# Kernel optimization log

Measured on AMD Instinct MI355X. Metric: run time of the kernel, lower is better.

The kernel has to match this reference:

```python
"""Two-layer interleaved hybrid decoder trunk (post-norm DeepNorm residuals).

Layer i uses token mixer (i mod 2): 0 -> forgetting attention (FoX), 1 -> multi-scale retention (RetNet,
chunkwise-recurrent form). Every layer is followed by a hierarchical (top-1 group, top-2 expert) SwiGLU MoE,
then a Gemma-3n style per-layer input embedding is gated in.

Inputs:  x (BATCH, SEQ, D_MODEL) f32, p (DEPTH, BATCH, SEQ, 256) f32, positions (BATCH, SEQ) int32, weights.
Output:  (BATCH, SEQ, D_MODEL).
"""
import jax, jax.numpy as jnp
from jax import lax

D_MODEL = 1024
BATCH = 4
SEQ = 4096
DEPTH = 2

N_MIXERS = 2
PLE_DIM = 256
FOX_HEADS = 16
FOX_HEAD_DIM = D_MODEL // FOX_HEADS
FOX_BLOCK = 128
FOX_IN = 3 * D_MODEL + FOX_HEADS
RET_HEADS = 4
RET_KEY_DIM = D_MODEL // RET_HEADS
RET_VAL_DIM = 2 * D_MODEL // RET_HEADS
RET_CHUNK = 128
RET_IN = 2 * D_MODEL + 2 * (2 * D_MODEL)
ROPE_BASE = 10000.0
N_GROUPS = 4
EXPERTS_PER_GROUP = 4
N_EXPERTS = N_GROUPS * EXPERTS_PER_GROUP
D_EXPERT = 512
TOP_K_IN_GROUP = 2
DEEPNORM_ALPHA = (2.0 * DEPTH) ** 0.25
DEEPNORM_BETA = (8.0 * DEPTH) ** -0.25
LN_EPS = 1e-5
N_FOX_LAYERS = (DEPTH + 1) // 2
N_RET_LAYERS = DEPTH // 2


def layer_norm(x, g, b):
    xf = x.astype(jnp.float32)
    mu = jnp.mean(xf, axis=-1, keepdims=True)
    var = jnp.mean(jnp.square(xf - mu), axis=-1, keepdims=True)
    y = (xf - mu) * lax.rsqrt(var + LN_EPS)
    return (y * g.astype(jnp.float32) + b.astype(jnp.float32)).astype(x.dtype)


def fox_attention(x, w_in, b_f, w_out):
    """Causal softmax attention with cumulative log-forget-gate bias, swept over 128-query blocks."""
    B, S, _ = x.shape
    H, dh = FOX_HEADS, FOX_HEAD_DIM
    proj = x @ w_in
    q, k, v, f = jnp.split(proj, [D_MODEL, 2 * D_MODEL, 3 * D_MODEL], axis=-1)
    q = q.reshape(B, S, H, dh).transpose(0, 2, 1, 3)
    k = k.reshape(B, S, H, dh).transpose(0, 2, 1, 3)
    v = v.reshape(B, S, H, dh).transpose(0, 2, 1, 3)
    log_f = jax.nn.log_sigmoid((f + b_f).astype(jnp.float32))
    c = jnp.cumsum(log_f, axis=1).transpose(0, 2, 1)
    nb = S // FOX_BLOCK
    q_blocks = q.reshape(B, H, nb, FOX_BLOCK, dh).transpose(2, 0, 1, 3, 4)
    c_blocks = c.reshape(B, H, nb, FOX_BLOCK).transpose(2, 0, 1, 3)
    key_pos = jnp.arange(S)
    scale = FOX_HEAD_DIM ** -0.5

    def one_block(args):
        qb, cb, blk = args
        q_pos = blk * FOX_BLOCK + jnp.arange(FOX_BLOCK)
        s = jnp.einsum('bhqd,bhkd->bhqk', qb, k).astype(jnp.float32) * scale
        s = s + (cb[..., :, None] - c[:, :, None, :])
        s = jnp.where(key_pos[None, :] <= q_pos[:, None], s, -jnp.inf)
        pr = jax.nn.softmax(s, axis=-1).astype(v.dtype)
        return jnp.einsum('bhqk,bhkd->bhqd', pr, v)

    o = lax.map(one_block, (q_blocks, c_blocks, jnp.arange(nb)))
    o = o.transpose(1, 0, 3, 2, 4).reshape(B, S, D_MODEL)
    return o @ w_out


def rotary(x, positions):
    """x: (B,S,H,d); positions: (B,S)."""
    d = x.shape[-1]
    half = d // 2
    inv_freq = ROPE_BASE ** (-jnp.arange(0, d, 2, dtype=jnp.float32) / d)
    ang = positions.astype(jnp.float32)[..., None] * inv_freq
    cos = jnp.cos(ang)[:, :, None, :].astype(x.dtype)
    sin = jnp.sin(ang)[:, :, None, :].astype(x.dtype)
    x1, x2 = x[..., :half], x[..., half:]
    return jnp.concatenate([x1 * cos - x2 * sin, x2 * cos + x1 * sin], axis=-1)


def retention(x, positions, w_in, w_out):
    """Multi-scale retention, chunkwise recurrent: intra-chunk decay-masked parallel + inter-chunk state."""
    B, S, _ = x.shape
    H, dk, dv, C = RET_HEADS, RET_KEY_DIM, RET_VAL_DIM, RET_CHUNK
    nc = S // C
    proj = x @ w_in
    q, k, v, g = jnp.split(proj, [D_MODEL, 2 * D_MODEL, 4 * D_MODEL], axis=-1)
    q = rotary(q.reshape(B, S, H, dk), positions)
    k = rotary(k.reshape(B, S, H, dk), positions) * (dk ** -0.5)
    v = v.reshape(B, S, H, dv)

    def to_chunks(t, d):
        return t.reshape(B, nc, C, H, d).transpose(1, 0, 3, 2, 4).astype(jnp.float32)

    qc, kc, vc = to_chunks(q, dk), to_chunks(k, dk), to_chunks(v, dv)
    log_gamma = jnp.log(1.0 - 2.0 ** (-5.0 - jnp.arange(H, dtype=jnp.float32)))
    idx = jnp.arange(C, dtype=jnp.float32)
    diff = idx[:, None] - idx[None, :]
    decay_intra = jnp.where(diff >= 0, jnp.exp(jnp.maximum(diff, 0.0)[None] * log_gamma[:, None, None]), 0.0)
    q_decay = jnp.exp((idx + 1.0)[None, :] * log_gamma[:, None])
    k_decay = jnp.exp((C - 1.0 - idx)[None, :] * log_gamma[:, None])
    chunk_decay = jnp.exp(C * log_gamma)

    def step(state, inp):
        qi, ki, vi = inp
        scores = jnp.einsum('bhid,bhjd->bhij', qi, ki) * decay_intra[None]
        o = jnp.einsum('bhij,bhje->bhie', scores, vi)
        o = o + jnp.einsum('bhid,bhde->bhie', qi * q_decay[None, :, :, None], state)
        new_state = state * chunk_decay[None, :, None, None] + jnp.einsum(
            'bhjd,bhje->bhde', ki * k_decay[None, :, :, None], vi)
        return new_state, o

    state0 = jnp.zeros((B, H, dk, dv), jnp.float32)
    _, o = lax.scan(step, state0, (qc, kc, vc))
    o = o.transpose(1, 0, 3, 2, 4).reshape(B, S, H, dv)
    mu = jnp.mean(o, axis=-1, keepdims=True)
    var = jnp.mean(jnp.square(o - mu), axis=-1, keepdims=True)
    o = ((o - mu) * lax.rsqrt(var + LN_EPS)).reshape(B, S, 2 * D_MODEL).astype(x.dtype)
    return (jax.nn.silu(g) * o) @ w_out


def hierarchical_moe(x, w_group, b_group, w_router, b_router, w_gate, w_up, w_down):
    """Top-1 group (weighted by its softmax prob) then top-2 experts within the group (renormalised)."""
    B, S, _ = x.shape
    xt = x.reshape(B * S, D_MODEL)
    xf = xt.astype(jnp.float32)
    pg = jax.nn.softmax(xf @ w_group.astype(jnp.float32) + b_group.astype(jnp.float32), axis=-1)
    g_val, g_idx = lax.top_k(pg, 1)
    el = (xf @ w_router.astype(jnp.float32) + b_router.astype(jnp.float32)).reshape(-1, N_GROUPS, EXPERTS_PER_GROUP)
    el = jnp.take_along_axis(el, g_idx[:, :, None], axis=1)[:, 0]
    pe = jax.nn.softmax(el, axis=-1)
    e_val, e_idx = lax.top_k(pe, TOP_K_IN_GROUP)
    e_val = e_val / jnp.sum(e_val, axis=-1, keepdims=True)
    weights = g_val * e_val
    expert_ids = g_idx * EXPERTS_PER_GROUP + e_idx
    combine = jnp.sum(jax.nn.one_hot(expert_ids, N_EXPERTS, dtype=jnp.float32) * weights[..., None], axis=1)
    combine = combine.astype(xt.dtype)
    y = jnp.zeros_like(xt)
    for e in range(N_EXPERTS):
        h = jax.nn.silu(xt @ w_gate[e]) * (xt @ w_up[e])
        y = y + combine[:, e:e + 1] * (h @ w_down[e])
    return y.reshape(B, S, D_MODEL)


def setup_inputs(seed: int = 0) -> dict:
    key = jax.random.key(seed)
    ks = jax.random.split(key, 24)
    nrm = jax.random.normal
    D = D_MODEL
    beta = DEEPNORM_BETA
    x = nrm(ks[0], (BATCH, SEQ, D), jnp.float32)
    p = nrm(ks[1], (DEPTH, BATCH, SEQ, PLE_DIM), jnp.float32)
    positions = jnp.broadcast_to(jnp.arange(SEQ, dtype=jnp.int32)[None, :], (BATCH, SEQ))
    fox_w_in = nrm(ks[2], (N_FOX_LAYERS, D, FOX_IN), jnp.float32) * D ** -0.5
    fox_w_in = fox_w_in.at[:, :, 2 * D:3 * D].multiply(beta)
    fox_b_f = jax.random.uniform(ks[3], (N_FOX_LAYERS, FOX_HEADS), jnp.float32, 1.0, 5.0)
    fox_w_out = nrm(ks[4], (N_FOX_LAYERS, D, D), jnp.float32) * D ** -0.5 * beta
    ret_w_in = nrm(ks[5], (N_RET_LAYERS, D, RET_IN), jnp.float32) * D ** -0.5
    ret_w_in = ret_w_in.at[:, :, 2 * D:4 * D].multiply(beta)
    ret_w_out = nrm(ks[6], (N_RET_LAYERS, 2 * D, D), jnp.float32) * (2 * D) ** -0.5 * beta
    ln1_g = 1.0 + 0.05 * nrm(ks[7], (DEPTH, D), jnp.float32)
    ln1_b = 0.02 * nrm(ks[8], (DEPTH, D), jnp.float32)
    ln2_g = 1.0 + 0.05 * nrm(ks[9], (DEPTH, D), jnp.float32)
    ln2_b = 0.02 * nrm(ks[10], (DEPTH, D), jnp.float32)
    moe_w_group = nrm(ks[11], (DEPTH, D, N_GROUPS), jnp.float32) * D ** -0.5
    moe_b_group = 0.01 * nrm(ks[12], (DEPTH, N_GROUPS), jnp.float32)
    moe_w_router = nrm(ks[13], (DEPTH, D, N_EXPERTS), jnp.float32) * D ** -0.5
    moe_b_router = 0.01 * nrm(ks[14], (DEPTH, N_EXPERTS), jnp.float32)
    moe_w_gate = nrm(ks[15], (DEPTH, N_EXPERTS, D, D_EXPERT), jnp.float32) * D ** -0.5
    moe_w_up = nrm(ks[16], (DEPTH, N_EXPERTS, D, D_EXPERT), jnp.float32) * D ** -0.5 * beta
    moe_w_down = nrm(ks[17], (DEPTH, N_EXPERTS, D_EXPERT, D), jnp.float32) * D_EXPERT ** -0.5 * beta
    ple_w_proj = nrm(ks[18], (DEPTH, PLE_DIM, D), jnp.float32) * PLE_DIM ** -0.5
    ple_w_gate = nrm(ks[19], (DEPTH, D, D), jnp.float32) * D ** -0.5
    ple_b_gate = 0.02 * nrm(ks[20], (DEPTH, D), jnp.float32)
    return {"x": x, "p": p, "positions": positions,
            "fox_w_in": fox_w_in, "fox_b_f": fox_b_f, "fox_w_out": fox_w_out,
            "ret_w_in": ret_w_in, "ret_w_out": ret_w_out,
            "ln1_g": ln1_g, "ln1_b": ln1_b, "ln2_g": ln2_g, "ln2_b": ln2_b,
            "moe_w_group": moe_w_group, "moe_b_group": moe_b_group,
            "moe_w_router": moe_w_router, "moe_b_router": moe_b_router,
            "moe_w_gate": moe_w_gate, "moe_w_up": moe_w_up, "moe_w_down": moe_w_down,
            "ple_w_proj": ple_w_proj, "ple_w_gate": ple_w_gate, "ple_b_gate": ple_b_gate}


def reference(x, p, positions, fox_w_in, fox_b_f, fox_w_out, ret_w_in, ret_w_out,
              ln1_g, ln1_b, ln2_g, ln2_b, moe_w_group, moe_b_group, moe_w_router, moe_b_router,
              moe_w_gate, moe_w_up, moe_w_down, ple_w_proj, ple_w_gate, ple_b_gate):
    for i in range(DEPTH):
        j = i // N_MIXERS
        if i % N_MIXERS == 0:
            h = fox_attention(x, fox_w_in[j], fox_b_f[j], fox_w_out[j])
        else:
            h = retention(x, positions, ret_w_in[j], ret_w_out[j])
        x = layer_norm(DEEPNORM_ALPHA * x + h, ln1_g[i], ln1_b[i])
        m = hierarchical_moe(x, moe_w_group[i], moe_b_group[i], moe_w_router[i], moe_b_router[i],
                             moe_w_gate[i], moe_w_up[i], moe_w_down[i])
        x = layer_norm(DEEPNORM_ALPHA * x + m, ln2_g[i], ln2_b[i])
        gate = jax.nn.sigmoid(x @ ple_w_gate[i] + ple_b_gate[i])
        x = x + gate * (p[i] @ ple_w_proj[i])
    return x
```

## Files before the change

kernel.hip:

```cpp
#include <hip/hip_runtime.h>
#include <hip/hip_cooperative_groups.h>
#include <cstdio>
#include <cstdint>
namespace cg = cooperative_groups;

#ifndef MEGA
#define MEGA 1
#endif

typedef unsigned short u16;
using bf16x8 = __attribute__((ext_vector_type(8))) short;
using f32x4 = __attribute__((ext_vector_type(4))) float;
#define DEVI __device__ __forceinline__

constexpr int T = 16384, SEQ = 4096;
constexpr size_t MiB = 1ull << 20;
constexpr float ALPHA = 1.4142135623730951f;
constexpr float LN_EPS = 1e-5f;
constexpr int NPH = 23;
constexpr int LDS_BYTES = 100352;

constexpr size_t W0_QKV = 0, W0_OUT = 7 * MiB, W0_GU = 9 * MiB, W0_D = 41 * MiB, W0_PG = 57 * MiB, W0_PP = 59 * MiB;
constexpr size_t QKV0 = 60 * MiB, X1B0 = 60 * MiB, YBUF0 = 60 * MiB, HBUF0 = 124 * MiB, X2B0 = 124 * MiB;
constexpr size_t VR0 = 156 * MiB, PP0 = 220 * MiB, XB0 = 284 * MiB, O0 = 284 * MiB, X3B = 284 * MiB;
constexpr size_t PB = 316 * MiB, CS = 324 * MiB, LOGF = 340 * MiB, C8 = 341 * MiB, LISTS = 342 * MiB, TOKW = 343 * MiB;
constexpr size_t GNST = 343 * MiB + 512 * 1024, CNT = 344 * MiB;
constexpr size_t WRIN = 0, WROUT = 12 * MiB, Q1 = 16 * MiB, K1 = 48 * MiB, KTD = 80 * MiB, VT = 112 * MiB, O1 = 48 * MiB;
constexpr size_t KV = 176 * MiB, SP = 240 * MiB, W1_GU = 176 * MiB, W1_D = 208 * MiB, W1_PG = 224 * MiB, W1_PP = 226 * MiB;
constexpr size_t VR1 = 112 * MiB, PP1 = 240 * MiB, X1B1 = 16 * MiB, HBUF1 = 80 * MiB, YBUF1 = 0, X2B1 = 80 * MiB;

struct P {
  const float *x, *p; const int* pos;
  const float *fox_w_in, *fox_b_f, *fox_w_out, *ret_w_in, *ret_w_out, *ln1_g, *ln1_b, *ln2_g, *ln2_b;
  const float *w_group, *b_group, *w_router, *b_router, *w_gate, *w_up, *w_down, *ple_proj, *ple_gate, *ple_b;
  float* out; char* ws;
};

DEVI float bf2f(u16 b) { return __uint_as_float(((unsigned)b) << 16); }
DEVI u16 f2bf(float f) { unsigned u = __float_as_uint(f); u += 0x7FFFu + ((u >> 16) & 1u); return (u16)(u >> 16); }
DEVI unsigned pack2(float a, float b) { return (unsigned)f2bf(a) | ((unsigned)f2bf(b) << 16); }
DEVI float wsum(float v) {
#pragma unroll
  for (int o = 32; o >= 1; o >>= 1) v += __shfl_xor(v, o);
  return v;
}
DEVI float siluf(float v) { return v / (1.f + __expf(-v)); }
DEVI float logsig(float z) { return fminf(z, 0.f) - log1pf(__expf(-fabsf(z))); }

struct GemmLoad {
  const u16 *a0, *a1, *b0, *b1;
  const u16 *c0, *c1, *d0, *d1;
  int nt1, nt2;
};
DEVI void glds16(const u16* g, char* l) {
  __builtin_amdgcn_global_load_lds((const __attribute__((address_space(1))) void*)g, (__attribute__((address_space(3))) void*)l, 16, 0, 0);
}
template <class Epi>
DEVI void gemm_tile(const GemmLoad& L, int nt_max, char* lds, int tid, Epi&& epi) {
  const int wid = tid >> 6, lane = tid & 63, wr = wid >> 1, wc = wid & 1, fr = lane & 15, fq = lane >> 4;
  f32x4 acc[4][4];
#pragma unroll
  for (int m = 0; m < 4; ++m)
#pragma unroll
    for (int n = 0; n < 4; ++n) acc[m][n] = f32x4{0.f, 0.f, 0.f, 0.f};
  const int nt = L.nt1 + L.nt2;
  auto stage = [&](int t, int buf) {
    char* sa = lds + buf * 16384 + tid * 16; char* sb = sa + 8192;
    const u16 *pa0, *pa1, *pb0, *pb1;
    if (t < L.nt1) { pa0 = L.a0 + t * 32; pa1 = L.a1 + t * 32; pb0 = L.b0 + t * 32; pb1 = L.b1 + t * 32; }
    else { const int t2 = t - L.nt1; pa0 = L.c0 + t2 * 32; pa1 = L.c1 + t2 * 32; pb0 = L.d0 + t2 * 32; pb1 = L.d1 + t2 * 32; }
    glds16(pa0, sa); glds16(pa1, sa + 4096); glds16(pb0, sb); glds16(pb1, sb + 4096);
  };
  if (nt > 0) stage(0, 0);
  for (int t = 0; t < nt_max; ++t) {
    asm volatile("s_waitcnt vmcnt(0)" ::: "memory");
    __syncthreads();
    if (t + 1 < nt) stage(t + 1, (t + 1) & 1);
    if (t < nt) {
      const char* sa = lds + (t & 1) * 16384; const char* sb = sa + 8192;
      bf16x8 af[4], bfv[4];
#pragma unroll
      for (int m = 0; m < 4; ++m) af[m] = *reinterpret_cast<const bf16x8*>(sa + (wr * 64 + m * 16 + fr) * 64 + fq * 16);
#pragma unroll
      for (int n = 0; n < 4; ++n) bfv[n] = *reinterpret_cast<const bf16x8*>(sb + (wc * 64 + n * 16 + fr) * 64 + fq * 16);
#pragma unroll
      for (int m = 0; m < 4; ++m)
#pragma unroll
        for (int n = 0; n < 4; ++n) acc[m][n] = __builtin_amdgcn_mfma_f32_16x16x32_bf16(af[m], bfv[n], acc[m][n], 0, 0, 0);
    }
  }
  __syncthreads();
  epi(acc, wr, wc, fr, fq);
}
template <class TF>
DEVI void run_tiles(int ntiles, int vb, int nvb, TF&& f) {
  const int niter = (ntiles + nvb - 1) / nvb;
  for (int it = 0; it < niter; ++it) { const int tile = it * nvb + vb; const bool valid = tile < ntiles; f(valid ? tile : 0, valid); }
}
DEVI void set_seg1(GemmLoad& L, const u16* A, size_t lda, const u16* B, size_t ldb, int nt, int tid) {
  const int r = tid >> 2, kc = (tid & 3) * 8;
  L.a0 = A + (size_t)r * lda + kc; L.a1 = A + (size_t)(r + 64) * lda + kc;
  L.b0 = B + (size_t)r * ldb + kc; L.b1 = B + (size_t)(r + 64) * ldb + kc;
  L.c0 = L.a0; L.c1 = L.a1; L.d0 = L.b0; L.d1 = L.b1; L.nt1 = nt; L.nt2 = 0;
}

DEVI int rowmap(int mode, int n) {
  if (mode == 0) return n;
  if (mode == 1 || mode == 2) { const int tile = n >> 6, w = n & 63, wc = w >> 5, rr = w & 31; return tile * 128 + wc * 64 + (mode == 2 ? 32 : 0) + rr; }
  const int hh = n >> 8, ip = n & 255, comp = ip >> 7, i = ip & 127, th = i >> 6, w = i & 63, wc = w >> 5, rr = w & 31;
// ... 122 lines not shown
#define PAF(k) __builtin_bit_cast(bf16x8, pw##k)
#define VFR(i) (bf16x8){vlo[i][0], vlo[i][1], vlo[i][2], vlo[i][3], vhi[i][0], vhi[i][1], vhi[i][2], vhi[i][3]}
#define VRD(i) do { vlo[i] = vtr(vp_ + (((i) >> 2) * 4096 + ((i) & 3) * 1024)); vhi[i] = vtr(vp_ + (((i) >> 2) * 4096 + ((i) & 3) * 1024 + 512)); } while (0)
#define KRD(G, d0) do { if (G) { kload2(kf, kp0 + sl_next, d0); SBAR(); } } while (0)
#define GAPA(MF, a0, a1, a2, a3, W0, W1, PW) do { MF; sacc += a0; sacc += a1; sacc += a2; sacc += a3; W0; W1; PIN(PW); PIN(sacc); SBAR(); } while (0)
#define GAPB(MF, X, i) do { MF; X[i] = EX(X[i]); X[i + 1] = EX(X[i + 1]); X[i + 2] = EX(X[i + 2]); X[i + 3] = EX(X[i + 3]); PIN(X); SBAR(); } while (0)
#define STEP(C0, C1, P0, P1, t, MASK, GK, GV, GL) do { BIAS(C0, C1, t); SBAR(); \
    const lds_cptr vp_ = vp0 + sl_prev; \
    VRD(0); SBAR(); float sacc = P0[0] + P0[1]; \
                    GAPA(C0 = MFMA(kf[0], qr[0], C0), P0[2], P0[3], P0[4], P0[5],     pw0[0] = PKW(P0, 0),  pw0[1] = PKW(P0, 2),  pw0); \
    VRD(4); SBAR(); GAPA(C1 = MFMA(kf[1], qr[0], C1), P0[6], P0[7], P0[8], P0[9],     pw0[2] = PKW(P0, 4),  pw0[3] = PKW(P0, 6),  pw0); \
    VRD(1); SBAR(); GAPA(C0 = MFMA(kf[2], qr[1], C0),    P0[10], P0[11], P0[12], P0[13], pw1[0] = PKW(P0, 8),  pw1[1] = PKW(P0, 10), pw1); \
    VRD(5); SBAR(); GAPA(C1 = MFMA(kf[3], qr[1], C1),    P0[14], P0[15], P1[0], P1[1],   pw1[2] = PKW(P0, 12), pw1[3] = PKW(P0, 14), pw1); \
    VRD(2); SBAR(); GAPA(C0 = MFMA(kf[4], qr[2], C0),    P1[2], P1[3], P1[4], P1[5],     pw2[0] = PKW(P1, 0),  pw2[1] = PKW(P1, 2),  pw2); \
    VRD(6); SBAR(); GAPA(C1 = MFMA(kf[5], qr[2], C1),    P1[6], P1[7], P1[8], P1[9],     pw2[2] = PKW(P1, 4),  pw2[3] = PKW(P1, 6),  pw2); \
    VRD(3); SBAR(); GAPA(C0 = MFMA(kf[6], qr[3], C0),    P1[10], P1[11], P1[12], P1[13], pw3[0] = PKW(P1, 8),  pw3[1] = PKW(P1, 10), pw3); \
    VRD(7); SBAR(); GAPA(C1 = MFMA(kf[7], qr[3], C1),    P1[14], P1[15], 0.f, 0.f,       pw3[2] = PKW(P1, 12), pw3[3] = PKW(P1, 14), pw3); \
    l_reg += sacc; \
    if (GK) DMA_K((t) + 3, sl_cur); if (GV) DMA_V((t) + 1, sl_next); \
    if (MASK) cmask(C0, C1, (t) - (NT - 4), qrel, hi); \
    { const float rm = __builtin_fmaf(rowmax(C0, C1), C2, -mhat); resc = false; \
      if (__builtin_expect(__any(rm > (float)THR), 0)) { const float dl = __builtin_fmaxf(rm, 0.f); mhat += dl; \
          const float f = __builtin_amdgcn_exp2f(-dl); l_reg *= f; if (hi == 0) wsf[r32] = f; resc = true; } } \
    const float nmh = -mhat; SBAR(); \
    GAPB(o[0] = MFMA(PAF(0), VFR(0), o[0]), C0, 0);              GAPB(o[1] = MFMA(PAF(0), VFR(4), o[1]), C0, 4); \
    KRD(GL, 0); GAPB(o[0] = MFMA(PAF(1), VFR(1), o[0]), C0, 8);  KRD(GL, 1); GAPB(o[1] = MFMA(PAF(1), VFR(5), o[1]), C0, 12); \
    KRD(GL, 2); GAPB(o[0] = MFMA(PAF(2), VFR(2), o[0]), C1, 0);  KRD(GL, 3); GAPB(o[1] = MFMA(PAF(2), VFR(6), o[1]), C1, 4); \
    GAPB(o[0] = MFMA(PAF(3), VFR(3), o[0]), C1, 8);              GAPB(o[1] = MFMA(PAF(3), VFR(7), o[1]), C1, 12); \
    } while (0)
  int t = 1;
  for (; t + 5 < NT; t += 2) {
    STEP(pB0, pB1, pA0, pA1, t, false, true, true, true);     WAIT_BAR(2); RESC(); ROT();
    STEP(pA0, pA1, pB0, pB1, t + 1, false, true, true, true); WAIT_BAR(2); RESC(); ROT();
  }
#define ENDW(tt) do { if ((tt) + 3 < NT) { WAIT_BAR(2); } else if ((tt) + 2 < NT) { WAIT_BAR(1); } else { WAIT_BAR(0); } } while (0)
  for (; t + 1 < NT; t += 2) {
    STEP(pB0, pB1, pA0, pA1, t, true, (t + 3 < NT), (t + 1 < NT), (t + 1 < NT));         ENDW(t);     RESC(); ROT();
    STEP(pA0, pA1, pB0, pB1, t + 1, true, (t + 4 < NT), (t + 2 < NT), (t + 2 < NT));     ENDW(t + 1); RESC(); ROT();
  }
  STEP(pB0, pB1, pA0, pA1, NT - 1, true, false, false, false); RESC();
  { float sacc = pB0[0] + pB0[1];
#pragma unroll
    for (int r = 2; r < 16; ++r) sacc += pB0[r];
#pragma unroll
    for (int r = 0; r < 16; ++r) sacc += pB1[r];
    l_reg += sacc;
    pw0 = (u32x4){PKW(pB0, 0), PKW(pB0, 2), PKW(pB0, 4), PKW(pB0, 6)}; pw1 = (u32x4){PKW(pB0, 8), PKW(pB0, 10), PKW(pB0, 12), PKW(pB0, 14)};
    pw2 = (u32x4){PKW(pB1, 0), PKW(pB1, 2), PKW(pB1, 4), PKW(pB1, 6)}; pw3 = (u32x4){PKW(pB1, 8), PKW(pB1, 10), PKW(pB1, 12), PKW(pB1, 14)};
    const lds_cptr vp_ = vp0 + sl_cur; _Pragma("unroll") for (int i = 0; i < 8; ++i) VRD(i);
    o[0] = MFMA(PAF(0), VFR(0), o[0]); o[1] = MFMA(PAF(0), VFR(4), o[1]); o[0] = MFMA(PAF(1), VFR(1), o[0]); o[1] = MFMA(PAF(1), VFR(5), o[1]);
    o[0] = MFMA(PAF(2), VFR(2), o[0]); o[1] = MFMA(PAF(2), VFR(6), o[1]); o[0] = MFMA(PAF(3), VFR(3), o[0]); o[1] = MFMA(PAF(3), VFR(7), o[1]); }
  { auto rr = __builtin_amdgcn_permlane32_swap(__float_as_uint(l_reg), __float_as_uint(l_reg), false, false); l_reg = __uint_as_float(rr[0]) + __uint_as_float(rr[1]); }
  if (hi == 0) wsf[32 + r32] = l_reg; asm volatile("s_waitcnt lgkmcnt(0)" ::: "memory");
  float rli[16];
#pragma unroll
  for (int r = 0; r < 16; ++r) rli[r] = __builtin_amdgcn_rcpf(wsf[32 + crow(r, hi)]);
  u16* Ow = O + (rowbase + q0 + wid * QBLK) * DMO + h * D; u16* stg = (u16*)(lds + LDS_OST) + wid * 2048;
#pragma unroll
  for (int r = 0; r < 16; ++r) { const int orow = crow(r, hi);
#pragma unroll
    for (int d0 = 0; d0 < 2; ++d0) stg[orow * 64 + d0 * 32 + r32] = f2bf(o[d0][r] * rli[r]); }
  asm volatile("s_waitcnt lgkmcnt(0)" ::: "memory");
#pragma unroll
  for (int i = 0; i < 4; ++i) { const int row = i * 8 + (lane >> 3), ch = lane & 7; *(u32x4*)(Ow + (long)row * DMO + ch * 8) = *(const u32x4*)(stg + row * 64 + ch * 8); }
  asm volatile("s_waitcnt lgkmcnt(0)\n\ts_barrier" ::: "memory");
#undef DMA_K
#undef DMA_V
#undef ROT
#undef EX
#undef RESC
#undef BIAS
#undef PKW
#undef PAF
#undef VFR
#undef VRD
#undef KRD
#undef ENDW
#undef GAPA
#undef GAPB
#undef STEP
}
}

template <int ph>
DEVI void run_phase(const P& p, char* smem) {
  const int half = threadIdx.x >> 8, tid = threadIdx.x & 255;
  const int vb = blockIdx.x * 2 + half, nvb = gridDim.x * 2;
  char* hl = smem + half * 32768;
  const int lane = threadIdx.x & 63;
  const int gw = blockIdx.x * 8 + (threadIdx.x >> 6), nw = gridDim.x * 8;
  char* ws = p.ws;
  (void)hl; (void)lane; (void)gw; (void)nw; (void)vb; (void)nvb; (void)tid;
  {
    constexpr int layer = (ph >= 10) ? 1 : 0;
    switch (ph) {
    case 0: {
      float* tl = (float*)smem;
      if (blockIdx.x == 0 && threadIdx.x < 32) ((int*)(ws + CNT))[threadIdx.x] = 0;
      econv(p.x, (u16*)(ws + XB0), (size_t)T * 1024);
      econv(p.p, (u16*)(ws + PB), (size_t)T * 256);
      tconv(p.fox_w_in, 0, 3088, 1024, 3072, 1, (u16*)(ws + W0_QKV), 0, 0, tl);
      {
        const int gt = blockIdx.x * 512 + threadIdx.x;
        if (gt < 16384) { const int n = gt >> 10, k = gt & 1023; ((u16*)(ws + W0_QKV))[(size_t)(3072 + n) * 1024 + k] = f2bf(p.fox_w_in[(size_t)k * 3088 + 3072 + n]); }
      }
      tconv(p.fox_w_out, 0, 1024, 1024, 1024, 1, (u16*)(ws + W0_OUT), 0, 0, tl);
      tconv(p.w_gate, 1024 * 512, 512, 1024, 512, 16, (u16*)(ws + W0_GU), 1024 * 1024, 1, tl);
      tconv(p.w_up, 1024 * 512, 512, 1024, 512, 16, (u16*)(ws + W0_GU), 1024 * 1024, 2, tl);
      tconv(p.w_down, 512 * 1024, 1024, 512, 1024, 16, (u16*)(ws + W0_D), 1024 * 512, 0, tl);
      tconv(p.ple_gate, 0, 1024, 1024, 1024, 1, (u16*)(ws + W0_PG), 0, 0, tl);
      tconv(p.ple_proj, 0, 1024, 256, 1024, 1, (u16*)(ws + W0_PP), 0, 0, tl);
    } break;
    case 1: {
      const u16* xb = (const u16*)(ws + XB0); const u16* w = (const u16*)(ws + W0_QKV);
      u16* qkv = (u16*)(ws + QKV0); float* logf_ = (float*)(ws + LOGF);
      run_tiles(128 * 25, vb, nvb, [&](int tile, bool valid) {
        const int mt = tile / 25, ntile = tile % 25;
        GemmLoad L; set_seg1(L, xb + (size_t)mt * 128 * 1024, 1024, w + (size_t)ntile * 128 * 1024, 1024, valid ? 32 : 0, tid);
        gemm_tile(L, 32, hl, tid, [&](f32x4 (&acc)[4][4], int wr, int wc, int fr, int fq) {
          if (!valid) return;
          if (ntile < 24) {
#pragma unroll
            for (int m = 0; m < 4; ++m)
#pragma unroll
              for (int n = 0; n < 4; ++n)
#pragma unroll
                for (int j = 0; j < 4; ++j) {
                  const int row = mt * 128 + wr * 64 + m * 16 + fq * 4 + j, col = ntile * 128 + wc * 64 + n * 16 + fr;
                  qkv[(size_t)row * 3072 + col] = f2bf(acc[m][n][j]);
                }
          } else if (wc == 0) {
            const float bf_ = p.fox_b_f[fr];
#pragma unroll
            for (int m = 0; m < 4; ++m)
#pragma unroll
              for (int j = 0; j < 4; ++j) {
                const int row = mt * 128 + wr * 64 + m * 16 + fq * 4 + j;
                logf_[row * 16 + fr] = logsig(acc[m][0][j] + bf_);
              }
          }
        });
      });
    } break;
    case 2: {
      const float* logf_ = (const float*)(ws + LOGF); float* c8 = (float*)(ws + C8);
      for (int bh = gw; bh < 64; bh += nw) {
        const int b = bh >> 4, h = bh & 15;
        const float* src = logf_ + (size_t)(b * SEQ + lane * 64) * 16 + h;
        float s = 0.f;
        for (int i = 0; i < 64; ++i) s += src[i * 16];
        float incl = s;
#pragma unroll
        for (int o = 1; o < 64; o <<= 1) { const float t2 = __shfl_up(incl, o); if (lane >= o) incl += t2; }
        float run = incl - s;
        float* dst = c8 + (size_t)bh * SEQ + lane * 64;
        for (int i = 0; i < 64; ++i) { run += src[i * 16]; dst[i] = 8.f * run; }
      }
    } break;
    case 3: {
      const u16* qkv = (const u16*)(ws + QKV0); const float* c8 = (const float*)(ws + C8); u16* O = (u16*)(ws + O0);
      for (int item = blockIdx.x; item < 512; item += gridDim.x) {
        const int x = item & 7, kk = item >> 3, bh = x + 8 * (kk >> 3), j = kk & 7;
        fa::attn_unit(bh >> 4, bh & 15, j, qkv, qkv + 1024, qkv + 2048, O, c8 + (size_t)bh * SEQ, smem);
        fa::attn_unit(bh >> 4, bh & 15, fa::NQB - 1 - j, qkv, qkv + 1024, qkv + 2048, O, c8 + (size_t)bh * SEQ, smem);
      }
    } break;
// ... 348 lines not shown
          s[0] = s[0] * cd + __uint_as_float(v.x << 16); s[1] = s[1] * cd + __uint_as_float(v.x & 0xffff0000u);
          s[2] = s[2] * cd + __uint_as_float(v.y << 16); s[3] = s[3] * cd + __uint_as_float(v.y & 0xffff0000u);
          s[4] = s[4] * cd + __uint_as_float(v.z << 16); s[5] = s[5] * cd + __uint_as_float(v.z & 0xffff0000u);
          s[6] = s[6] * cd + __uint_as_float(v.w << 16); s[7] = s[7] * cd + __uint_as_float(v.w & 0xffff0000u);
        }
      }
    } break;
    case 14: {
      const u16* q1 = (const u16*)(ws + Q1); const u16* vt = (const u16*)(ws + VT); const u16* kv = (const u16*)(ws + KV); const u16* sp = (const u16*)(ws + SP);
      u16* o1 = (u16*)(ws + O1);
      run_tiles(256 * 8, vb, nvb, [&](int tile, bool valid) {
        const int item = tile >> 3, mt = (tile >> 2) & 1, ntile = tile & 3; const int b = item >> 6, h = (item >> 4) & 3, c = item & 15;
        const size_t t0 = (size_t)b * SEQ + c * 256;
        GemmLoad L; set_seg1(L, sp + (size_t)item * 65536 + (size_t)mt * 128 * 256, 256, vt + (size_t)(h * 512 + ntile * 128) * T + t0, T, valid ? 4 * (mt + 1) : 0, tid);
        { const int r = tid >> 2, kc = (tid & 3) * 8;
          const u16* A2 = q1 + (t0 + mt * 128) * 1024 + h * 256; const u16* B2 = kv + (size_t)item * 131072 + (size_t)ntile * 128 * 256;
          L.c0 = A2 + (size_t)r * 1024 + kc; L.c1 = A2 + (size_t)(r + 64) * 1024 + kc; L.d0 = B2 + (size_t)r * 256 + kc; L.d1 = B2 + (size_t)(r + 64) * 256 + kc; L.nt2 = valid ? 8 : 0; }
        const float lg2 = gamma_log2(h);
        gemm_tile(L, 16, hl, tid, [&](f32x4 (&acc)[4][4], int wr, int wc, int fr, int fq) {
          if (!valid) return;
#pragma unroll
          for (int m = 0; m < 4; ++m)
#pragma unroll
            for (int j = 0; j < 4; ++j) {
              const int ii = mt * 128 + wr * 64 + m * 16 + fq * 4 + j; const float sc = exp2f((float)(ii + 1) * lg2);
#pragma unroll
              for (int n = 0; n < 4; ++n) o1[(t0 + ii) * 2048 + h * 512 + ntile * 128 + wc * 64 + n * 16 + fr] = f2bf(acc[m][n][j] * sc);
            }
        });
      });
    } break;
    case 15: {
      const u16* o1 = (const u16*)(ws + O1); float2* st = (float2*)(ws + GNST);
      for (int it = gw; it < T * 4; it += nw) {
        const uint4 v = *reinterpret_cast<const uint4*>(o1 + (size_t)it * 512 + lane * 8);
        float f[8] = {__uint_as_float(v.x << 16), __uint_as_float(v.x & 0xffff0000u), __uint_as_float(v.y << 16), __uint_as_float(v.y & 0xffff0000u),
                      __uint_as_float(v.z << 16), __uint_as_float(v.z & 0xffff0000u), __uint_as_float(v.w << 16), __uint_as_float(v.w & 0xffff0000u)};
        float s = 0.f;
#pragma unroll
        for (int e = 0; e < 8; ++e) s += f[e];
        const float mu = wsum(s) * (1.f / 512.f);
        float sq = 0.f;
#pragma unroll
        for (int e = 0; e < 8; ++e) { const float d = f[e] - mu; sq += d * d; }
        const float rstd = rsqrtf(wsum(sq) * (1.f / 512.f) + LN_EPS);
        if (lane == 0) st[it] = make_float2(mu, rstd);
      }
      float* tl = (float*)smem;
      const size_t lo = (size_t)16 * 1024 * 512;
      tconv(p.w_gate + lo, 1024 * 512, 512, 1024, 512, 16, (u16*)(ws + W1_GU), 1024 * 1024, 1, tl);
      tconv(p.w_up + lo, 1024 * 512, 512, 1024, 512, 16, (u16*)(ws + W1_GU), 1024 * 1024, 2, tl);
      tconv(p.w_down + lo, 512 * 1024, 1024, 512, 1024, 16, (u16*)(ws + W1_D), 1024 * 512, 0, tl);
      tconv(p.ple_gate + (size_t)1024 * 1024, 0, 1024, 1024, 1024, 1, (u16*)(ws + W1_PG), 0, 0, tl);
      tconv(p.ple_proj + (size_t)256 * 1024, 0, 1024, 256, 1024, 1, (u16*)(ws + W1_PP), 0, 0, tl);
    } break;
    case 16: {
      const u16* A = (const u16*)(ws + X3B); const u16* W = (const u16*)(ws + WRIN) + (size_t)4096 * 1024;
      u16* o1 = (u16*)(ws + O1); const float2* st = (const float2*)(ws + GNST);
      run_tiles(128 * 16, vb, nvb, [&](int tile, bool valid) {
        const int mt = tile >> 4, ntile = tile & 15;
        GemmLoad L; set_seg1(L, A + (size_t)mt * 128 * 1024, 1024, W + (size_t)ntile * 128 * 1024, 1024, valid ? 32 : 0, tid);
        gemm_tile(L, 32, hl, tid, [&](f32x4 (&acc)[4][4], int wr, int wc, int fr, int fq) {
          if (!valid) return;
          const int hh = ntile >> 2;
#pragma unroll
          for (int m = 0; m < 4; ++m)
#pragma unroll
            for (int j = 0; j < 4; ++j) {
              const int tok = mt * 128 + wr * 64 + m * 16 + fq * 4 + j; const float2 ms = st[tok * 4 + hh];
#pragma unroll
              for (int n = 0; n < 4; ++n) {
                const size_t idx = (size_t)tok * 2048 + ntile * 128 + wc * 64 + n * 16 + fr;
                o1[idx] = f2bf(siluf(acc[m][n][j]) * ((bf2f(o1[idx]) - ms.x) * ms.y));
              }
            }
        });
      });
    } break;
    default: break;
    }
  }
}

#define PHASE(n) if (ph0 <= n && n < ph1) { run_phase<n>(p, smem); if (n + 1 < ph1) grid.sync(); }
__global__ void __launch_bounds__(512) mega(P p, int ph0, int ph1) {
  extern __shared__ __attribute__((aligned(16))) char smem[];
  cg::grid_group grid = cg::this_grid();
  PHASE(0) PHASE(1) PHASE(2) PHASE(3) PHASE(4) PHASE(5) PHASE(6) PHASE(7) PHASE(8) PHASE(9) PHASE(10) PHASE(11)
  PHASE(12) PHASE(13) PHASE(14) PHASE(15) PHASE(16) PHASE(17) PHASE(18) PHASE(19) PHASE(20) PHASE(21) PHASE(22)
}

extern "C" void kernel_launch(void* const* d_in, const int* in_sizes, int n_in, void* d_out, int out_size, void* d_ws, size_t ws_size, hipStream_t stream) {
  static int grid_blocks = 0;
  if (!grid_blocks) {
    int dev = 0, cus = 0, per_cu = 0;
    hipGetDevice(&dev);
    hipDeviceGetAttribute(&cus, hipDeviceAttributeMultiprocessorCount, dev);
    hipFuncSetAttribute((const void*)mega, hipFuncAttributeMaxDynamicSharedMemorySize, LDS_BYTES);
    hipOccupancyMaxActiveBlocksPerMultiprocessor(&per_cu, (const void*)mega, 512, LDS_BYTES);
    if (per_cu < 1) { fprintf(stderr, "occupancy query returned %d\n", per_cu); per_cu = 1; }
    grid_blocks = cus * 1;
    if (ws_size < 345 * MiB) fprintf(stderr, "workspace too small: %zu\n", ws_size);
  }
  P p{};
  p.x = (const float*)d_in[0]; p.p = (const float*)d_in[1]; p.pos = (const int*)d_in[2];
  p.fox_w_in = (const float*)d_in[3]; p.fox_b_f = (const float*)d_in[4]; p.fox_w_out = (const float*)d_in[5];
  p.ret_w_in = (const float*)d_in[6]; p.ret_w_out = (const float*)d_in[7];
  p.ln1_g = (const float*)d_in[8]; p.ln1_b = (const float*)d_in[9]; p.ln2_g = (const float*)d_in[10]; p.ln2_b = (const float*)d_in[11];
  p.w_group = (const float*)d_in[12]; p.b_group = (const float*)d_in[13]; p.w_router = (const float*)d_in[14]; p.b_router = (const float*)d_in[15];
  p.w_gate = (const float*)d_in[16]; p.w_up = (const float*)d_in[17]; p.w_down = (const float*)d_in[18];
  p.ple_proj = (const float*)d_in[19]; p.ple_gate = (const float*)d_in[20]; p.ple_b = (const float*)d_in[21];
  p.out = (float*)d_out; p.ws = (char*)d_ws;
#if MEGA
  int ph0 = 0, ph1 = NPH;
  void* args[] = {&p, &ph0, &ph1};
  hipError_t e = hipLaunchCooperativeKernel((const void*)mega, dim3(grid_blocks), dim3(512), args, LDS_BYTES, stream);
  if (e != hipSuccess) fprintf(stderr, "cooperative launch failed: %s (grid %d)\n", hipGetErrorString(e), grid_blocks);
#else
  for (int ph = 0; ph < NPH; ++ph) hipLaunchKernelGGL(mega, dim3(grid_blocks), dim3(512), LDS_BYTES, stream, p, ph, ph + 1);
#endif
}
```

Before: 3.881 ms.

## Replace cooperative grid.sync with hierarchical per-XCD atomic barrier

Swaps the cooperative-groups grid barrier between the 23 phases for a custom two-level barrier. Blocks first count arrivals per XCD, then one leader per XCD arrives at a top-level counter, using agent-scope atomics, release/acquire fences and sleep-spinning with a timeout escape. The goal is to cut contention and latency of the 22 grid-wide syncs. It adds a per-launch memset of the barrier words and an extra LDS slot, and relies on the hardware XCC id register and on correct fencing for memory visibility.

Result: faster. 3.376 ms (-13.0%).

```diff
diff --git a/kernel.hip b/kernel.hip
--- a/kernel.hip
+++ b/kernel.hip
@@ -18,13 +18,13 @@
 constexpr float ALPHA = 1.4142135623730951f;
 constexpr float LN_EPS = 1e-5f;
 constexpr int NPH = 23;
-constexpr int LDS_BYTES = 100352;
+constexpr int LDS_BYTES = 100352 + 16;
 
 constexpr size_t W0_QKV = 0, W0_OUT = 7 * MiB, W0_GU = 9 * MiB, W0_D = 41 * MiB, W0_PG = 57 * MiB, W0_PP = 59 * MiB;
 constexpr size_t QKV0 = 60 * MiB, X1B0 = 60 * MiB, YBUF0 = 60 * MiB, HBUF0 = 124 * MiB, X2B0 = 124 * MiB;
 constexpr size_t VR0 = 156 * MiB, PP0 = 220 * MiB, XB0 = 284 * MiB, O0 = 284 * MiB, X3B = 284 * MiB;
 constexpr size_t PB = 316 * MiB, CS = 324 * MiB, LOGF = 340 * MiB, C8 = 341 * MiB, LISTS = 342 * MiB, TOKW = 343 * MiB;
-constexpr size_t GNST = 343 * MiB + 512 * 1024, CNT = 344 * MiB;
+constexpr size_t GNST = 343 * MiB + 512 * 1024, CNT = 344 * MiB, BARW = 344 * MiB + 4096;
 constexpr size_t WRIN = 0, WROUT = 12 * MiB, Q1 = 16 * MiB, K1 = 48 * MiB, KTD = 80 * MiB, VT = 112 * MiB, O1 = 48 * MiB;
 constexpr size_t KV = 176 * MiB, SP = 240 * MiB, W1_GU = 176 * MiB, W1_D = 208 * MiB, W1_PG = 224 * MiB, W1_PP = 226 * MiB;
 constexpr size_t VR1 = 112 * MiB, PP1 = 240 * MiB, X1B1 = 16 * MiB, HBUF1 = 80 * MiB, YBUF1 = 0, X2B1 = 80 * MiB;
@@ -313,6 +313,76 @@
 }
 }
 
+#define XB_TMO      128
+#define XB_XCNT(j)  (256  + 64 * (j))
+#define XB_XSUB(j)  (1280 + 64 * (j))
+#define XB_XGEN(j)  (2304 + 64 * (j))
+#define XB_TOP      3328
+#define XB_TOPGEN   3392
+#define XCD_BAR_WORDS 3456
+#define XB_SPIN_CAP (1u << 18)
+#define LAS __attribute__((address_space(3)))
+
+__device__ __forceinline__ unsigned xb_ld(unsigned* p)              { return __hip_atomic_load(p, __ATOMIC_RELAXED, __HIP_MEMORY_SCOPE_AGENT); }
+__device__ __forceinline__ unsigned xb_add(unsigned* p, unsigned v) { return __hip_atomic_fetch_add(p, v, __ATOMIC_RELAXED, __HIP_MEMORY_SCOPE_AGENT); }
+__device__ __forceinline__ unsigned xb_xcc_id() { return (unsigned)__builtin_amdgcn_s_getreg((3 << 11) | 20) & 0xFu; }
+#define XB_SPIN(cond, bar) do { unsigned _sp = 0; while (cond) { __builtin_amdgcn_s_sleep(1); \
+    if ((++_sp & 255u) == 0u) { if (xb_ld(&(bar)[XB_TMO])) break; if (_sp > XB_SPIN_CAP) { atomicAdd(&(bar)[XB_TMO], 1u); break; } } } } while (0)
+
+struct XcdBarrier {
+    unsigned* bar; unsigned x;
+    volatile LAS unsigned* st;
+};
+
+__device__ __forceinline__ XcdBarrier xcd_barrier_post(unsigned* bar, volatile LAS unsigned* st) {
+    XcdBarrier b; b.bar = bar; b.x = xb_xcc_id(); b.st = st;
+    if (threadIdx.x == 0) (void)xb_add(&bar[XB_XCNT(b.x)], 1u);
+    return b;
+}
+__device__ __forceinline__ void xcd_barrier_complete(unsigned* bar, unsigned x, unsigned& nloc, unsigned& nx) {
+    const unsigned G = gridDim.x * gridDim.y * gridDim.z;
+    unsigned sum, cnt, mine, sp = 0u;
+    for (;;) {
+        sum = 0u; cnt = 0u; mine = 0u;
+#pragma unroll
+        for (unsigned j = 0; j < 16; ++j) { const unsigned c = xb_ld(&bar[XB_XCNT(j)]); sum += c; cnt += (c > 0u) ? 1u : 0u; mine = (j == x) ? c : mine; }
+        if (sum == G) break;
+        __builtin_amdgcn_s_sleep(1);
+        if ((++sp & 255u) == 0u) { if (xb_ld(&bar[XB_TMO])) break; if (sp > XB_SPIN_CAP) { atomicAdd(&bar[XB_TMO], 1u); break; } }
+    }
+    nloc = mine > 0u ? mine : 1u; nx = cnt > 0u ? cnt : 1u;
+}
+
+__device__ __forceinline__ void xcd_barrier(const XcdBarrier& b) {
+    asm volatile("s_waitcnt vmcnt(0)" ::: "memory");
+    __syncthreads();
+    if (threadIdx.x == 0) {
+        unsigned* bar = b.bar;
+        __builtin_amdgcn_s_waitcnt(0);
+        unsigned nloc = b.st[0], nx = b.st[1];
+        if (nloc == 0u) { xcd_barrier_complete(bar, b.x, nloc, nx); b.st[0] = nloc; b.st[1] = nx; }
+        const unsigned old = xb_add(&bar[XB_XSUB(b.x)], 1u);
+        const unsigned gen = old / nloc;
+        if (old + 1u == (gen + 1u) * nloc) {
+            __builtin_amdgcn_fence(__ATOMIC_RELEASE, "agent");
+            asm volatile("s_waitcnt vmcnt(0)" ::: "memory");
+            const unsigned og = xb_add(&bar[XB_TOP], 1u);
+            const unsigned tg = og / nx;
+            if (og + 1u == (tg + 1u) * nx) xb_add(&bar[XB_TOPGEN], 1u);
+            else XB_SPIN(xb_ld(&bar[XB_TOPGEN]) == tg, bar);
+            __builtin_amdgcn_fence(__ATOMIC_ACQUIRE, "agent");
+            xb_add(&bar[XB_XGEN(b.x)], 1u);
+            asm volatile("s_waitcnt vmcnt(0)" ::: "memory");
+        } else {
+            XB_SPIN(xb_ld(&bar[XB_XGEN(b.x)]) == gen, bar);
+            __builtin_amdgcn_fence(__ATOMIC_ACQUIRE, "agent");
+            asm volatile("s_waitcnt vmcnt(0)" ::: "memory");
+        }
+    }
+    __syncthreads();
+}
+
+
 template <int ph>
 DEVI void run_phase(const P& p, char* smem) {
   const int half = threadIdx.x >> 8, tid = threadIdx.x & 255;
@@ -827,10 +897,19 @@
   }
 }
 
-#define PHASE(n) if (ph0 <= n && n < ph1) { run_phase<n>(p, smem); if (n + 1 < ph1) grid.sync(); }
+#ifndef DBL
+#define DBL 0u
+#endif
+#define GSYNC() xcd_barrier(xb)
+#define PHASE(n) if (ph0 <= n && n < ph1) { run_phase<n>(p, smem); if ((DBL >> n) & 1u) { GSYNC(); run_phase<n>(p, smem); } if (n + 1 < ph1) GSYNC(); }
 __global__ void __launch_bounds__(512) mega(P p, int ph0, int ph1) {
   extern __shared__ __attribute__((aligned(16))) char smem[];
   cg::grid_group grid = cg::this_grid();
+  if (ph0 < 0) grid.sync();
+  volatile LAS unsigned* xst = (volatile LAS unsigned*)(smem + LDS_BYTES - 16);
+  if (threadIdx.x == 0) { xst[0] = 0u; xst[1] = 0u; }
+  __syncthreads();
+  XcdBarrier xb = xcd_barrier_post((unsigned*)(p.ws + BARW), xst);
   PHASE(0) PHASE(1) PHASE(2) PHASE(3) PHASE(4) PHASE(5) PHASE(6) PHASE(7) PHASE(8) PHASE(9) PHASE(10) PHASE(11)
   PHASE(12) PHASE(13) PHASE(14) PHASE(15) PHASE(16) PHASE(17) PHASE(18) PHASE(19) PHASE(20) PHASE(21) PHASE(22)
 }
@@ -857,6 +936,7 @@
   p.ple_proj = (const float*)d_in[19]; p.ple_gate = (const float*)d_in[20]; p.ple_b = (const float*)d_in[21];
   p.out = (float*)d_out; p.ws = (char*)d_ws;
 #if MEGA
+  hipMemsetAsync((char*)d_ws + BARW, 0, XCD_BAR_WORDS * 4, stream);
   int ph0 = 0, ph1 = NPH;
   void* args[] = {&p, &ph0, &ph1};
   hipError_t e = hipLaunchCooperativeKernel((const void*)mega, dim3(grid_blocks), dim3(512), args, LDS_BYTES, stream);
```
